# Kernel optimization log

Hardware: AMD Instinct MI355X
Metric: run time of the kernel (lower is better)

Reference implementation:

```python
import math
import jax, jax.numpy as jnp
from jax import lax

D_MODEL = 1024
BATCH = 8
SEQ = 2048
DEPTH = 1
DEC_BATCH = 128
DEC_SEQ = 8

S5_WIDTH = D_MODEL // 2
S5_GROUP = 16
S5_GROUPS = S5_WIDTH // S5_GROUP
S5_STATE = 64
RWKV_WIDTH = D_MODEL - S5_WIDTH
RWKV_HEAD = 64
RWKV_HEADS = RWKV_WIDTH // RWKV_HEAD
W_LORA = 64
A_LORA = 64
G_LORA = 128
RWKV_COLS = 3 * RWKV_WIDTH + W_LORA + A_LORA + G_LORA
IN_COLS = S5_WIDTH + RWKV_COLS
PEER_HEADS = 8
N_KEYS = 128
N_EXPERTS = N_KEYS * N_KEYS
PEER_TOPK = 16
PEER_KEY_DIM = 128
PEER_HALF = PEER_KEY_DIM // 2
PEER_BLOCK = 128
NORM_EPS = 1e-6
GN_EPS = 64e-5


F32 = jnp.float32


def rmsnorm(x, g):
    x32 = x.astype(F32)
    return x32 * lax.rsqrt(jnp.mean(x32 * x32, axis=-1, keepdims=True) + NORM_EPS) * g.astype(F32)


def s5_mixer(u, h_re0, h_im0, a_re, a_im, log_dt, b_re, b_im, c_re, c_im, d_skip, w_glu, b_glu):
    nb, T, _ = u.shape
    u32 = u.astype(F32)
    ug = u32.reshape(nb, T, S5_GROUPS, S5_GROUP)
    dt = jnp.exp(log_dt.astype(F32))[:, None]
    lam_re, lam_im = a_re.astype(F32), a_im.astype(F32)
    mag = jnp.exp(lam_re * dt)
    ang = lam_im * dt
    lb_re, lb_im = mag * jnp.cos(ang), mag * jnp.sin(ang)
    den = lam_re * lam_re + lam_im * lam_im
    n_re, n_im = lb_re - 1.0, lb_im
    coef_re = (n_re * lam_re + n_im * lam_im) / den
    coef_im = (n_im * lam_re - n_re * lam_im) / den
    b_re32, b_im32 = b_re.astype(F32), b_im.astype(F32)
    bb_re = coef_re[..., None] * b_re32 - coef_im[..., None] * b_im32
    bb_im = coef_re[..., None] * b_im32 + coef_im[..., None] * b_re32
    bu_re = jnp.einsum('btgh,gph->tbgp', ug, bb_re)
    bu_im = jnp.einsum('btgh,gph->tbgp', ug, bb_im)
    h_re0, h_im0 = h_re0.astype(F32), h_im0.astype(F32)
    bu_re = bu_re.at[0].add(lb_re * h_re0 - lb_im * h_im0)
    bu_im = bu_im.at[0].add(lb_re * h_im0 + lb_im * h_re0)
    a_re_t = jnp.broadcast_to(lb_re, (T, 1, S5_GROUPS, S5_STATE))
    a_im_t = jnp.broadcast_to(lb_im, (T, 1, S5_GROUPS, S5_STATE))

    def combine(left, right):
        ar1, ai1, br1, bi1 = left
        ar2, ai2, br2, bi2 = right
        return (ar2 * ar1 - ai2 * ai1, ar2 * ai1 + ai2 * ar1,
                ar2 * br1 - ai2 * bi1 + br2, ar2 * bi1 + ai2 * br1 + bi2)

    _, _, hs_re, hs_im = lax.associative_scan(combine, (a_re_t, a_im_t, bu_re, bu_im), axis=0)
    y = (jnp.einsum('ghp,tbgp->btgh', c_re.astype(F32), hs_re)
         - jnp.einsum('ghp,tbgp->btgh', c_im.astype(F32), hs_im))
    y = y.reshape(nb, T, S5_WIDTH) + d_skip.astype(F32) * u32
    y = jax.nn.gelu(y, approximate=False)
    y = y * jax.nn.sigmoid(y @ w_glu + b_glu)
    return y, hs_re[-1], hs_im[-1]


def rwkv7_mixer(p, shift0, S0, mu, w0, w2, a0, a2, g2, k_k, k_a, r_k, gn_w, gn_b):
    nb, T, _ = p.shape
    p = p.astype(F32)
    p_prev = jnp.concatenate([shift0.astype(F32)[:, None, :], p[:, :-1]], axis=1)
    ps = p + (p_prev - p) * mu.astype(F32)
    o1 = RWKV_WIDTH
    r, k, v, w_lo, a_lo, g_lo = jnp.split(
        ps, [o1, 2 * o1, 3 * o1, 3 * o1 + W_LORA, 3 * o1 + W_LORA + A_LORA], axis=-1)
    w_raw = -jax.nn.softplus(-(w0 + jnp.tanh(w_lo) @ w2)) - 0.5
    decay = jnp.exp(-jnp.exp(w_raw))
    a = jax.nn.sigmoid(a0 + a_lo @ a2)
    g = jax.nn.sigmoid(g_lo) @ g2

    def heads(t):
        return t.reshape(nb, T, RWKV_HEADS, RWKV_HEAD)

    kk = heads(k * k_k)
    kk = kk / jnp.maximum(jnp.linalg.norm(kk, axis=-1, keepdims=True), 1e-12)
    k = k * (1.0 + (a - 1.0) * k_a)
    r_h, w_h, k_h, v_h, a_h = heads(r), heads(decay), heads(k), heads(v), heads(a)

    def step(S, inp):
        r_t, w_t, k_t, v_t, kk_t, a_t = inp
        sa = jnp.einsum('bhvk,bhk->bhv', S, -kk_t)
        S = (S * w_t[:, :, None, :] + sa[..., None] * (kk_t * a_t)[:, :, None, :]
             + v_t[..., None] * k_t[:, :, None, :])
        return S, jnp.einsum('bhvk,bhk->bhv', S, r_t)

    xs = (jnp.swapaxes(r_h, 0, 1), jnp.swapaxes(w_h, 0, 1), jnp.swapaxes(k_h, 0, 1),
          jnp.swapaxes(v_h, 0, 1), jnp.swapaxes(kk, 0, 1), jnp.swapaxes(a_h, 0, 1))
    S_T, y = lax.scan(step, S0.astype(F32), xs)
    y = jnp.swapaxes(y, 0, 1)
    mean = jnp.mean(y, axis=-1, keepdims=True)
    var = jnp.mean(jnp.square(y - mean), axis=-1, keepdims=True)
    y = (y - mean) * lax.rsqrt(var + GN_EPS)
    y = y * gn_w.reshape(RWKV_HEADS, RWKV_HEAD) + gn_b.reshape(RWKV_HEADS, RWKV_HEAD)
    y = y + jnp.sum(r_h * k_h * r_k, axis=-1, keepdims=True) * v_h
    y = y.reshape(nb, T, RWKV_WIDTH) * g
    return y, S_T, p[:, -1]


def peer_ffn(h, w_q, keys1, keys2, u_tab, v_tab):
    T = h.shape[0]
    n_blk = -(-T // PEER_BLOCK)
    hb = jnp.pad(h, ((0, n_blk * PEER_BLOCK - T), (0, 0))).reshape(n_blk, PEER_BLOCK, D_MODEL)
    k1 = keys1.astype(F32)
    k2 = keys2.astype(F32)

    def block(xb):
        q = (xb @ w_q).astype(F32).reshape(PEER_BLOCK, PEER_HEADS, 2, PEER_HALF)
        s1 = jnp.einsum('thd,hnd->thn', q[:, :, 0], k1)
        s2 = jnp.einsum('thd,hnd->thn', q[:, :, 1], k2)
        v1, i1 = lax.top_k(s1, PEER_TOPK)
        v2, i2 = lax.top_k(s2, PEER_TOPK)
        cand = (v1[..., :, None] + v2[..., None, :]).reshape(PEER_BLOCK, PEER_HEADS, PEER_TOPK * PEER_TOPK)
        cidx = (i1[..., :, None] * N_KEYS + i2[..., None, :]).reshape(PEER_BLOCK, PEER_HEADS, PEER_TOPK * PEER_TOPK)
        sc, pos = lax.top_k(cand, PEER_TOPK)
        idx = jnp.take_along_axis(cidx, pos, axis=-1)
        gate = jax.nn.softmax(sc, axis=-1)
        act = jax.nn.gelu(jnp.einsum('thkd,td->thk', jnp.take(u_tab, idx, axis=0), xb), approximate=False)
        return jnp.einsum('thk,thkd->td', gate * act, jnp.take(v_tab, idx, axis=0))

    return lax.map(block, hb).reshape(n_blk * PEER_BLOCK, D_MODEL)[:T]


def hybrid_layer(x, c, s5_re, s5_im, wkv, shift, prm):
    nb, T, _ = x.shape
    mod = jax.nn.silu(c.astype(F32)) @ prm["w_ada"] + prm["b_ada"]
    sh1, sc1, ga1, sh2, sc2, ga2 = jnp.split(mod[:, None, :], 6, axis=-1)
    h = rmsnorm(x, prm["norm1_g"]) * (1.0 + sc1) + sh1
    proj = h @ prm["w_in"]
    y_s5, s5_re, s5_im = s5_mixer(proj[..., :S5_WIDTH], s5_re, s5_im, prm["s5_a_re"], prm["s5_a_im"],
                                  prm["s5_log_dt"], prm["s5_b_re"], prm["s5_b_im"], prm["s5_c_re"],
                                  prm["s5_c_im"], prm["s5_d"], prm["w_glu"], prm["b_glu"])
    y_rw, wkv, shift = rwkv7_mixer(proj[..., S5_WIDTH:], shift, wkv, prm["rwkv_mu"], prm["rwkv_w0"],
                                   prm["rwkv_w2"], prm["rwkv_a0"], prm["rwkv_a2"], prm["rwkv_g2"],
                                   prm["rwkv_k_k"], prm["rwkv_k_a"], prm["rwkv_r_k"],
                                   prm["rwkv_gn_w"], prm["rwkv_gn_b"])
    x = x + ga1 * (jnp.concatenate([y_s5, y_rw], axis=-1) @ prm["w_out"])
    h = rmsnorm(x, prm["norm2_g"]) * (1.0 + sc2) + sh2
    ff = peer_ffn(h.reshape(nb * T, D_MODEL), prm["peer_w_q"], prm["peer_keys1"], prm["peer_keys2"],
                  prm["peer_u"], prm["peer_v"]).reshape(nb, T, D_MODEL)
    x = x + ga2 * ff
    return x, s5_re, s5_im, wkv, shift


def setup_inputs(seed: int = 0) -> dict:
    key = jax.random.key(seed)
    ks = iter(jax.random.split(key, 48))

    def nrm(shape, scale):
        return scale * jax.random.normal(next(ks), shape, F32)

    L = DEPTH
    d = D_MODEL
    a_im = jnp.broadcast_to(jnp.pi * jnp.arange(S5_STATE, dtype=F32), (L, S5_GROUPS, S5_STATE))
    return {
        "x_prompt": nrm((BATCH, SEQ, d), 1.0),
        "x_sample": nrm((DEC_BATCH, DEC_SEQ, d), 1.0),
        "state_s5_re": nrm((L, DEC_BATCH, S5_GROUPS, S5_STATE), 0.1),
        "state_s5_im": nrm((L, DEC_BATCH, S5_GROUPS, S5_STATE), 0.1),
        "state_wkv": nrm((L, DEC_BATCH, RWKV_HEADS, RWKV_HEAD, RWKV_HEAD), 0.1),
        "state_shift": nrm((L, DEC_BATCH, RWKV_COLS), 1.0),
        "c_prompt": nrm((BATCH, d), 1.0),
        "c_sample": nrm((DEC_BATCH, d), 1.0),
        "w_ada": nrm((L, d, 6 * d), 0.5 * d ** -0.5),
        "b_ada": nrm((L, 6 * d), 0.01),
        "norm1_g": 1.0 + nrm((L, d), 0.02),
        "norm2_g": 1.0 + nrm((L, d), 0.02),
        "w_in": nrm((L, d, IN_COLS), d ** -0.5),
        "w_out": nrm((L, S5_WIDTH + RWKV_WIDTH, d), (S5_WIDTH + RWKV_WIDTH) ** -0.5),
        "s5_a_re": -0.5 + nrm((L, S5_GROUPS, S5_STATE), 0.01),
        "s5_a_im": a_im + nrm((L, S5_GROUPS, S5_STATE), 0.01),
        "s5_log_dt": jax.random.uniform(next(ks), (L, S5_GROUPS), F32, math.log(1e-3), math.log(1e-1)),
        "s5_b_re": nrm((L, S5_GROUPS, S5_STATE, S5_GROUP), (2 * S5_GROUP) ** -0.5),
        "s5_b_im": nrm((L, S5_GROUPS, S5_STATE, S5_GROUP), (2 * S5_GROUP) ** -0.5),
        "s5_c_re": nrm((L, S5_GROUPS, S5_GROUP, S5_STATE), S5_STATE ** -0.5),
        "s5_c_im": nrm((L, S5_GROUPS, S5_GROUP, S5_STATE), S5_STATE ** -0.5),
        "s5_d": nrm((L, S5_WIDTH), 1.0),
        "w_glu": nrm((L, S5_WIDTH, S5_WIDTH), S5_WIDTH ** -0.5),
        "b_glu": nrm((L, S5_WIDTH), 0.01),
        "rwkv_mu": jax.random.uniform(next(ks), (L, RWKV_COLS), F32, 0.0, 1.0),
        "rwkv_w0": jax.random.uniform(next(ks), (L, RWKV_WIDTH), F32, -6.0, -1.0),
        "rwkv_w2": nrm((L, W_LORA, RWKV_WIDTH), 0.1),
        "rwkv_a0": nrm((L, RWKV_WIDTH), 0.1),
        "rwkv_a2": nrm((L, A_LORA, RWKV_WIDTH), 0.1),
        "rwkv_g2": nrm((L, G_LORA, RWKV_WIDTH), G_LORA ** -0.5),
        "rwkv_k_k": 0.85 + nrm((L, RWKV_WIDTH), 0.05),
        "rwkv_k_a": 1.0 + nrm((L, RWKV_WIDTH), 0.05),
        "rwkv_r_k": nrm((L, RWKV_HEADS, RWKV_HEAD), 0.1),
        "rwkv_gn_w": 1.0 + nrm((L, RWKV_WIDTH), 0.02),
        "rwkv_gn_b": nrm((L, RWKV_WIDTH), 0.01),
        "peer_w_q": nrm((L, d, PEER_HEADS * PEER_KEY_DIM), d ** -0.5),
        "peer_keys1": nrm((L, PEER_HEADS, N_KEYS, PEER_HALF), PEER_HALF ** -0.5),
# ... rest of the reference not shown
```

## Files before the change

kernel.hip:

```cpp
#include <hip/hip_runtime.h>
#include <hip/hip_cooperative_groups.h>
#include <stdint.h>
#include <stdio.h>
#include <string.h>
namespace cg = cooperative_groups;

#ifndef MULTI
#define MULTI 0
#endif
#ifndef DUP
#define DUP -1
#endif

typedef unsigned short bfu;
using bf16x8 = __attribute__((ext_vector_type(8))) short;
using f32x16 = __attribute__((ext_vector_type(16))) float;

constexpr int NTOK = 17408, NPT = 16384, NSQ = 136, DM = 1024, INC = 2304, RC = 1792;
constexpr int O_S5RE_P = 17825792, O_S5IM_P = 17842176, O_WKV_P = 17858560, O_SH_P = 18120704;
constexpr int O_S5RE_S = 18135040, O_S5IM_S = 18397184, O_WKV_S = 18659328, O_SH_S = 22853632;
constexpr float NORM_EPS = 1e-6f, GN_EPS = 64e-5f;
constexpr int NT = 256;
constexpr int LDS_BYTES = 75776;
constexpr int LDS_JOB = LDS_BYTES - 16;
// ... 278 lines not shown
      for (int i = tid; i < 160 * 128; i += NT) {
        const int r = i >> 7, k = i & 127;
        float v = 0.f;
        if (r < 136) { const float c = r < 8 ? p.cp[r * 1024 + kp * 128 + k] : p.cs[(r - 8) * 1024 + kp * 128 + k]; v = c / (1.f + __expf(-c)); }
        sa[r * 136 + k] = f2bf(v);
      }
      __syncthreads();
      const int n0 = slab * 128 + wid * 32;
      f32x16 acc[5];
#pragma unroll
      for (int m = 0; m < 5; ++m)
#pragma unroll
        for (int r = 0; r < 16; ++r) acc[m][r] = 0.f;
#pragma unroll 2
      for (int ks = 0; ks < 8; ++ks) {
        const float* wp = p.w_ada + (size_t)(kp * 128 + ks * 16 + lh * 8) * 6144 + n0 + l31;
        float bw[8];
#pragma unroll
        for (int j = 0; j < 8; ++j) bw[j] = wp[(size_t)j * 6144];
        bf16x8 bfr;
#pragma unroll
        for (int j = 0; j < 8; ++j) bfr[j] = (short)f2bf(bw[j]);
#pragma unroll
        for (int m = 0; m < 5; ++m) {
          const bf16x8 af = *(const bf16x8*)((const unsigned char*)sa + (m * 32 + l31) * 272 + (ks * 16 + lh * 8) * 2);
          acc[m] = __builtin_amdgcn_mfma_f32_32x32x16_bf16(af, bfr, acc[m], 0, 0, 0);
        }
      }
      const float bb = kp == 0 ? p.b_ada[n0 + l31] : 0.f;
      float* mp = p.mod + (size_t)(4 * lh) * 6144 + n0 + l31;
#pragma unroll
      for (int m = 0; m < 5; ++m) {
#pragma unroll
        for (int r = 0; r < 16; ++r) {
          const int row0 = m * 32 + (r & 3) + 8 * (r >> 2);
          if (row0 + 4 * lh < 136) atomicAdd(mp + row0 * 6144, acc[m][r] + bb);
          if ((r & 3) == 3) __builtin_amdgcn_sched_barrier(0);
        }
      }
    }
    __syncthreads();
  }
}

__device__ void phase1(const Params& p, unsigned char* lds) {
  const int ntile = 136 * 18;
  for (int t = blockIdx.x; t < ntile; t += gridDim.x) {
    const int mt = t / 18, nt = t % 18;
    auto al = [&](int row, int k, uint4& o0, uint4& o1, uint4& o2, uint4& o3) {
      const uint4* s_ = (const uint4*)(p.H1 + (size_t)row * 1024 + k);
      o0 = s_[0]; o1 = s_[1]; o2 = s_[2]; o3 = s_[3];
    };
    auto ep = [&](int row, int col, float4 v) {
      *(uint2*)(p.PJ + (size_t)row * INC + col) = make_uint2(pk2(v.x, v.y), pk2(v.z, v.w));
      if (col >= 512) {
        if (row < NPT) { if ((row & 2047) == 2047) *(float4*)(p.out + O_SH_P + (row >> 11) * RC + col - 512) = v; }
        else { const int r = row - NPT; if ((r & 7) == 7) *(float4*)(p.out + O_SH_S + (r >> 3) * RC + col - 512) = v; }
      }
    };
    gemm_tile(mt * 128, nt * 128, 1024, p.WinT, al, ep, lds);
  }
}

struct Cx { float r, i; };
__device__ __forceinline__ Cx cfma(const Cx a, const Cx b, const Cx c) { Cx o; o.r = a.r * b.r - a.i * b.i + c.r; o.i = a.r * b.i + a.i * b.r + c.i; return o; }
using f32x4 = __attribute__((ext_vector_type(4))) float;
constexpr int HIMG = 272;
template <int MT, bool OUT>
__device__ __forceinline__ void s5_chunk(const Params& p, const int tok0, const int nvalid, const int g, Cx (&st)[2], const int Gend,
                                         unsigned char* himg, const int lane) {
  const int c = lane & 31, half = lane >> 5;
  Cx l1[2], l2[2], l3[2], l4[2];
#pragma unroll
  for (int s = 0; s < 2; ++s) {
    const int gp = g * 64 + 32 * s + c;
    l1[s].r = p.lbre[gp]; l1[s].i = p.lbim[gp];
    const Cx z = {0.f, 0.f};
    l2[s] = cfma(l1[s], l1[s], z); l3[s] = cfma(l2[s], l1[s], z); l4[s] = cfma(l2[s], l2[s], z);
  }
  bf16x8 bfr[4];
#pragma unroll
  for (int nt = 0; nt < 4; ++nt) bfr[nt] = *(const bf16x8*)(p.BBh + ((size_t)(g * 128 + 32 * nt + c)) * 16 + 8 * half);
  bf16x8 cfr[4];
  float dsk = 0.f;
  if (OUT) {
#pragma unroll
    for (int ks = 0; ks < 4; ++ks) cfr[ks] = *(const bf16x8*)(p.CCh + ((size_t)(g * 16 + (lane & 15))) * 128 + 32 * ks + 8 * (lane >> 4));
    dsk = p.s5d[g * 16 + (lane & 15)];
  }
  Cx endst[2] = {st[0], st[1]};
#pragma unroll
  for (int mt = 0; mt < MT; ++mt) {
    bf16x8 af;
#pragma unroll
    for (int j = 0; j < 8; ++j) af[j] = 0;
    if (32 * mt + c < nvalid) af = *(const bf16x8*)(p.PJ + (size_t)(tok0 + 32 * mt + c) * INC + g * 16 + 8 * half);
#pragma unroll
    for (int s = 0; s < 2; ++s) {
      f32x16 bre, bim;
#pragma unroll
      for (int r = 0; r < 16; ++r) { bre[r] = 0.f; bim[r] = 0.f; }
      bre = __builtin_amdgcn_mfma_f32_32x32x16_bf16(af, bfr[s], bre, 0, 0, 0);
      bim = __builtin_amdgcn_mfma_f32_32x32x16_bf16(af, bfr[2 + s], bim, 0, 0, 0);
      Cx e[4], pe[4];
#pragma unroll
      for (int q = 0; q < 4; ++q) {
        Cx x; x.r = bre[4 * q]; x.i = bim[4 * q];
#pragma unroll
        for (int i = 1; i < 4; ++i) { Cx b_; b_.r = bre[4 * q + i]; b_.i = bim[4 * q + i]; x = cfma(l1[s], x, b_); bre[4 * q + i] = x.r; bim[4 * q + i] = x.i; }
        e[q] = x;
      }
#pragma unroll
      for (int q = 0; q < 4; ++q) { pe[q].r = __shfl_xor(e[q].r, 32); pe[q].i = __shfl_xor(e[q].i, 32); }
      Cx carry = st[s];
      Cx cin[4];
#pragma unroll
      for (int q = 0; q < 4; ++q) {
        const Cx ee = half ? pe[q] : e[q];
        const Cx eo = half ? e[q] : pe[q];
        const Cx cin_e = carry;
        carry = cfma(l4[s], carry, ee);
        if (8 * mt + 2 * q == Gend) endst[s] = carry;
        const Cx cin_o = carry;
        carry = cfma(l4[s], carry, eo);
        if (8 * mt + 2 * q + 1 == Gend) endst[s] = carry;
        cin[q] = half ? cin_o : cin_e;
      }
      st[s] = carry;
      if (OUT) {
        bfu* hi16 = (bfu*)himg;
#pragma unroll
        for (int q = 0; q < 4; ++q)
#pragma unroll
          for (int i = 0; i < 4; ++i) {
            const Cx lp = i == 0 ? l1[s] : (i == 1 ? l2[s] : (i == 2 ? l3[s] : l4[s]));
            Cx b_; b_.r = bre[4 * q + i]; b_.i = bim[4 * q + i];
            const Cx h = cfma(lp, cin[q], b_);
            const int tl = i + 8 * q + 4 * half;
            hi16[tl * (HIMG / 2) + 32 * s + c] = f2bf(h.r);
            hi16[tl * (HIMG / 2) + 64 + 32 * s + c] = f2bf(h.i);
          }
      }
    }
    if (OUT) {
      __builtin_amdgcn_wave_barrier();
#pragma unroll
      for (int rt = 0; rt < 2; ++rt) {
        f32x4 acc = {0.f, 0.f, 0.f, 0.f};
#pragma unroll
        for (int ks = 0; ks < 4; ++ks) {
          const bf16x8 a_ = *(const bf16x8*)(himg + (16 * rt + (lane & 15)) * HIMG + (32 * ks + 8 * (lane >> 4)) * 2);
          acc = __builtin_amdgcn_mfma_f32_16x16x32_bf16(a_, cfr[ks], acc, 0, 0, 0);
        }
#pragma unroll
        for (int r = 0; r < 4; ++r) {
          const int t = 32 * mt + 16 * rt + 4 * (lane >> 4) + r;
          if (t < nvalid) {
            const float u = bf2f(p.PJ[(size_t)(tok0 + t) * INC + g * 16 + (lane & 15)]);
            p.Y5[(size_t)(tok0 + t) * 512 + g * 16 + (lane & 15)] = gelu_(acc[r] + dsk * u);
          }
        }
      }
      __builtin_amdgcn_wave_barrier();
    }
  }
  st[0] = endst[0]; st[1] = endst[1];
}
__device__ void s5_pass_a(const Params& p) {
  const int lane = threadIdx.x & 63, gw = (blockIdx.x * NT + threadIdx.x) >> 6, nw = (gridDim.x * NT) >> 6;
  for (int job = gw; job < 8 * 32 * 32; job += nw) {
    const int c = job & 31, g = (job >> 5) & 31, b = job >> 10;
    Cx st[2] = {{0.f, 0.f}, {0.f, 0.f}};
    s5_chunk<2, false>(p, b * 2048 + c * 64, 64, g, st, 15, nullptr, lane);
    if (lane < 32) {
      float* e = p.E + (size_t)job * 128;
      e[lane] = st[0].r; e[32 + lane] = st[1].r; e[64 + lane] = st[0].i; e[96 + lane] = st[1].i;
    }
  }
}
__device__ void s5_job_c(const Params& p, int bj, bool prompt, unsigned char* lds) {
  const int lane = threadIdx.x & 63, wid = threadIdx.x >> 6;
  unsigned char* himg = lds + wid * (32 * HIMG);
  const int job = bj * 4 + wid;
  const int cc = lane & 31;
  if (prompt) {
    const int c = job & 31, g = (job >> 5) & 31, b = job >> 10;
    Cx L64[2], st[2];
#pragma unroll
    for (int s = 0; s < 2; ++s) { const int gp = g * 64 + 32 * s + cc; L64[s].r = p.lbLre[gp]; L64[s].i = p.lbLim[gp]; st[s].r = 0.f; st[s].i = 0.f; }
    const float* e = p.E + (size_t)(job - c) * 128;
    for (int j = 0; j < c; ++j) {
      Cx e0, e1;
      e0.r = e[j * 128 + cc]; e1.r = e[j * 128 + 32 + cc]; e0.i = e[j * 128 + 64 + cc]; e1.i = e[j * 128 + 96 + cc];
      st[0] = cfma(L64[0], st[0], e0); st[1] = cfma(L64[1], st[1], e1);
    }
    s5_chunk<2, true>(p, b * 2048 + c * 64, 64, g, st, 15, himg, lane);
    if (c == 31 && lane < 32) {
      float* o = p.out + O_S5RE_P + (b * 32 + g) * 64;
      o[lane] = st[0].r; o[32 + lane] = st[1].r;
      o = p.out + O_S5IM_P + (b * 32 + g) * 64;
      o[lane] = st[0].i; o[32 + lane] = st[1].i;
    }
  } else {
    const int g = job & 31, bs = job >> 5;
    Cx st[2];
    const float* r0 = p.s5re0 + ((size_t)bs * 32 + g) * 64;
    const float* i0 = p.s5im0 + ((size_t)bs * 32 + g) * 64;
    st[0].r = r0[cc]; st[1].r = r0[32 + cc]; st[0].i = i0[cc]; st[1].i = i0[32 + cc];
    s5_chunk<1, true>(p, NPT + bs * 8, 8, g, st, 1, himg, lane);
    if (lane < 32) {
      float* o = p.out + O_S5RE_S + ((size_t)bs * 32 + g) * 64;
      o[lane] = st[0].r; o[32 + lane] = st[1].r;
      o = p.out + O_S5IM_S + ((size_t)bs * 32 + g) * 64;
      o[lane] = st[0].i; o[32 + lane] = st[1].i;
    }
  }
}

__device__ __forceinline__ float tanh_fast(float x) { const float e = __expf(2.f * x); return 1.f - 2.f / (e + 1.f); }
template <int WHICH>
__device__ void lora_tiles(const Params& p, unsigned char* lds) {
  constexpr int base = WHICH == 0 ? 1536 : (WHICH == 1 ? 1600 : 1664);
  const int G_ = (int)gridDim.x;
  for (int t = (((int)blockIdx.x - WHICH * 544) % G_ + G_) % G_; t < 136 * 4; t += G_) {
    const int mt = t >> 2, nt = t & 3;
    auto al = [&](int row, int k, uint4& o0, uint4& o1, uint4& o2, uint4& o3) {
      const bfu* pc = p.PJ + (size_t)row * INC + 512 + base + k;
      const int tt = t_of(row);
      auto one = [&](int i) -> uint4 {
        const uint4 cu = *(const uint4*)(pc + i * 8);
        const float cur[8] = {bflo(cu.x), bfhi(cu.x), bflo(cu.y), bfhi(cu.y), bflo(cu.z), bfhi(cu.z), bflo(cu.w), bfhi(cu.w)};
        float prv[8];
        if (tt == 0) {
          if (row < NPT) {
#pragma unroll
            for (int j = 0; j < 8; ++j) prv[j] = 0.f;
          } else {
            const float4* s0 = (const float4*)(p.shift0 + (size_t)(sq_of(row) - 8) * RC + base + k + i * 8);
            const float4 a = s0[0], b_ = s0[1];
            prv[0] = a.x; prv[1] = a.y; prv[2] = a.z; prv[3] = a.w; prv[4] = b_.x; prv[5] = b_.y; prv[6] = b_.z; prv[7] = b_.w;
          }
        } else {
          const uint4 pu_ = *(const uint4*)(pc - INC + i * 8);
          prv[0] = bflo(pu_.x); prv[1] = bfhi(pu_.x); prv[2] = bflo(pu_.y); prv[3] = bfhi(pu_.y); prv[4] = bflo(pu_.z); prv[5] = bfhi(pu_.z); prv[6] = bflo(pu_.w); prv[7] = bfhi(pu_.w);
        }
        const float4 m0 = *(const float4*)(p.mu + base + k + i * 8), m1 = *(const float4*)(p.mu + base + k + i * 8 + 4);
        const float mm[8] = {m0.x, m0.y, m0.z, m0.w, m1.x, m1.y, m1.z, m1.w};
        float f[8];
#pragma unroll
        for (int j = 0; j < 8; ++j) {
          const float ps = cur[j] + (prv[j] - cur[j]) * mm[j];
          f[j] = WHICH == 0 ? tanh_fast(ps) : (WHICH == 1 ? ps : sigmoidf_(ps));
        }
        return make_uint4(pk2(f[0], f[1]), pk2(f[2], f[3]), pk2(f[4], f[5]), pk2(f[6], f[7]));
      };
      o0 = one(0); o1 = one(1); o2 = one(2); o3 = one(3);
    };
    auto ep = [&](int row, int col, float4 v4) {
      const size_t o = (size_t)row * 512 + col;
      const float v[4] = {v4.x, v4.y, v4.z, v4.w};
      float f[4];
      if (WHICH == 0) {
        const float4 w0 = *(const float4*)(p.w0 + col);
        const float ww[4] = {w0.x, w0.y, w0.z, w0.w};
#pragma unroll
        for (int j = 0; j < 4; ++j) {
          const float z = -(ww[j] + v[j]);
          const float sp = fmaxf(z, 0.f) + __logf(1.f + __expf(-fabsf(z)));
          f[j] = -__expf(-sp - 0.5f);
        }
        *(uint2*)(p.LD + o) = make_uint2(pk2(f[0], f[1]), pk2(f[2], f[3]));
      } else if (WHICH == 1) {
        const float4 a0 = *(const float4*)(p.a0 + col);
        const float aa[4] = {a0.x, a0.y, a0.z, a0.w};
#pragma unroll
        for (int j = 0; j < 4; ++j) f[j] = sigmoidf_(aa[j] + v[j]);
        *(uint2*)(p.AA + o) = make_uint2(pk2(f[0], f[1]), pk2(f[2], f[3]));
      } else {
        *(uint2*)(p.GG + o) = make_uint2(pk2(v[0], v[1]), pk2(v[2], v[3]));
      }
    };
    gemm_tile(mt * 128, nt * 128, WHICH == 2 ? 128 : 64, WHICH == 0 ? p.w2T : (WHICH == 1 ? p.a2T : p.g2T), al, ep, lds);
  }
}
__device__ void phase2(const Params& p, unsigned char* lds) {
  lora_tiles<0>(p, lds);
  lora_tiles<1>(p, lds);
  lora_tiles<2>(p, lds);
  s5_pass_a(p);
}

template <int CTRL>
__device__ __forceinline__ float dppf(float x) { return __uint_as_float((unsigned)__builtin_amdgcn_update_dpp(0, (int)__float_as_uint(x), CTRL, 0xf, 0xf, true)); }
template <int LPR>
__device__ __forceinline__ float red_lpr(float x) {
  x += dppf<0xB1>(x); x += dppf<0x4E>(x);
  if (LPR == 16) { x += dppf<0x141>(x); x += dppf<0x140>(x); }
  return x;
}
struct RwVec { float4 w, kk, b, k, r; };
template <int LPR, bool PROMPT>
__device__ void rwkv_job(const Params& p, int sq, int h, int rg, unsigned char* lds) {
  constexpr int ROWS = NT / LPR, KPL = 64 / LPR, NV = KPL / 4;
  float* Lr = (float*)lds;
  float* Lw = Lr + 17 * 64;
  float* Lk = Lw + 17 * 64;
  float* Lkk = Lk + 17 * 64;
  float* Lb = Lkk + 17 * 64;
  float* Lv = Lb + 17 * 64;
  float* Lyp0 = Lv + 17 * 64;
  const int tid = threadIdx.x;
  constexpr bool prompt = PROMPT;
  constexpr int T = PROMPT ? 2048 : 8;
  const int tokbase = prompt ? sq * 2048 : NPT + (sq - 8) * 8;
  const int row = tid / LPR, kq = tid % LPR;
  const int grow = rg * ROWS + row;
  float S[KPL];
  if (prompt) {
#pragma unroll
    for (int j = 0; j < KPL; ++j) S[j] = 0.f;
  } else {
    const float* s0 = p.wkv0 + (((size_t)(sq - 8) * 8 + h) * 64 + grow) * 64 + kq * KPL;
#pragma unroll
    for (int j = 0; j < NV; ++j) { const float4 v = ((const float4*)s0)[j]; S[j * 4] = v.x; S[j * 4 + 1] = v.y; S[j * 4 + 2] = v.z; S[j * 4 + 3] = v.w; }
  }
  const int tt = tid >> 4, kg = tid & 15, k4 = kg * 4;
  const int hc = h * 64 + k4;
  float mur[4], muk[4], muv[4], kkc[4], kac[4], rkc[4];
#pragma unroll
  for (int j = 0; j < 4; ++j) {
    mur[j] = p.mu[hc + j]; muk[j] = p.mu[512 + hc + j]; muv[j] = p.mu[1024 + hc + j];
    kkc[j] = p.k_k[hc + j]; kac[j] = p.k_a[hc + j]; rkc[j] = p.r_k[hc + j];
  }
  uint2 Acr, Ack, Acv, Aqr, Aqk, Aqv, Ald, Aaa;
  uint2 Bcr, Bck, Bcv, Bqr, Bqk, Bqv, Bld, Baa;
  auto gload = [&](int c0, uint2& cr, uint2& ck, uint2& cv, uint2& qr, uint2& qk, uint2& qv, uint2& ldv, uint2& aav) {
    const int cc0 = PROMPT ? min(c0, T - 16) : 0;
    const int nst = PROMPT ? 16 : 8;
    const int t = cc0 + (tt < nst ? tt : 0);
    const int tok = tokbase + t;
    const bfu* pc = p.PJ + (size_t)tok * INC + 512 + hc;
    const bfu* pp = pc - (t > 0 ? INC : 0);
    cr = *(const uint2*)(pc); ck = *(const uint2*)(pc + 512); cv = *(const uint2*)(pc + 1024);
    qr = *(const uint2*)(pp); qk = *(const uint2*)(pp + 512); qv = *(const uint2*)(pp + 1024);
    ldv = *(const uint2*)(p.LD + (size_t)tok * 512 + hc);
    aav = *(const uint2*)(p.AA + (size_t)tok * 512 + hc);
  };
  auto store_y = [&](int c0, const float* Lyp) {
    constexpr int nst = PROMPT ? 16 : 8;
    for (int i = tid; i < nst * ROWS; i += NT) {
      const int s = i / ROWS, rr = i % ROWS;
      const float4* yp = (const float4*)(Lyp + (size_t)i * LPR);
      float y = 0.f;
#pragma unroll
      for (int j = 0; j < LPR / 4; ++j) { const float4 v = yp[j]; y += (v.x + v.y) + (v.z + v.w); }
      p.out[(size_t)(tokbase + c0 + s) * 1024 + 512 + h * 64 + rg * ROWS + rr] = y;
    }
  };
  auto process = [&](int c0, int par, uint2& cr, uint2& ck, uint2& cv, uint2& qr, uint2& qk, uint2& qv, uint2& ldv, uint2& aav) {
    float* Lyp = Lyp0 + par * (16 * NT);
    constexpr int nst = PROMPT ? 16 : 8;
    const bool act = PROMPT ? true : (tt < nst);
    const int t = c0 + (act ? tt : 0);
    const int tok = tokbase + t;
    {
      float pr[4], pk_[4], pv_[4];
      if (t == 0) {
        if (prompt) {
#pragma unroll
          for (int j = 0; j < 4; ++j) pr[j] = pk_[j] = pv_[j] = 0.f;
        } else {
          const float* s0 = p.shift0 + (size_t)(sq - 8) * RC + hc;
#pragma unroll
          for (int j = 0; j < 4; ++j) { pr[j] = s0[j]; pk_[j] = s0[512 + j]; pv_[j] = s0[1024 + j]; }
        }
      } else {
        pr[0] = bflo(qr.x); pr[1] = bfhi(qr.x); pr[2] = bflo(qr.y); pr[3] = bfhi(qr.y);
        pk_[0] = bflo(qk.x); pk_[1] = bfhi(qk.x); pk_[2] = bflo(qk.y); pk_[3] = bfhi(qk.y);
        pv_[0] = bflo(qv.x); pv_[1] = bfhi(qv.x); pv_[2] = bflo(qv.y); pv_[3] = bfhi(qv.y);
      }
      const float c_r[4] = {bflo(cr.x), bfhi(cr.x), bflo(cr.y), bfhi(cr.y)};
      const float c_k[4] = {bflo(ck.x), bfhi(ck.x), bflo(ck.y), bfhi(ck.y)};
      const float c_v[4] = {bflo(cv.x), bfhi(cv.x), bflo(cv.y), bfhi(cv.y)};
      const float ld4[4] = {bflo(ldv.x), bfhi(ldv.x), bflo(ldv.y), bfhi(ldv.y)};
      const float aa4[4] = {bflo(aav.x), bfhi(aav.x), bflo(aav.y), bfhi(aav.y)};
      float r4[4], kx4[4], v4[4], w4[4], kk4[4];
      float ssq = 0.f, bon = 0.f;
#pragma unroll
      for (int j = 0; j < 4; ++j) {
        r4[j] = c_r[j] + (pr[j] - c_r[j]) * mur[j];
        const float kx = c_k[j] + (pk_[j] - c_k[j]) * muk[j];
        v4[j] = c_v[j] + (pv_[j] - c_v[j]) * muv[j];
        w4[j] = __expf(ld4[j]);
        kk4[j] = kx * kkc[j];
        ssq += kk4[j] * kk4[j];
        kx4[j] = kx * (1.f + (aa4[j] - 1.f) * kac[j]);
        bon += r4[j] * kx4[j] * rkc[j];
      }
      ssq = red_lpr<16>(ssq); bon = red_lpr<16>(bon);
      const float inv = rsqrtf(fmaxf(ssq, 1e-24f));
      __syncthreads();
      if (act) {
        *(float4*)(Lr + tt * 64 + k4) = make_float4(r4[0], r4[1], r4[2], r4[3]);
        *(float4*)(Lw + tt * 64 + k4) = make_float4(w4[0], w4[1], w4[2], w4[3]);
        *(float4*)(Lk + tt * 64 + k4) = make_float4(kx4[0], kx4[1], kx4[2], kx4[3]);
        *(float4*)(Lkk + tt * 64 + k4) = make_float4(kk4[0] * inv, kk4[1] * inv, kk4[2] * inv, kk4[3] * inv);
        *(float4*)(Lb + tt * 64 + k4) = make_float4(kk4[0] * inv * aa4[0], kk4[1] * inv * aa4[1], kk4[2] * inv * aa4[2], kk4[3] * inv * aa4[3]);
        *(float4*)(Lv + tt * 64 + k4) = make_float4(v4[0], v4[1], v4[2], v4[3]);
        (rg == 0 ? p.BON : p.BONX)[(size_t)tok * 8 + h] = bon;
      }
    }
    __syncthreads();
    if (PROMPT) store_y(max(c0 - 16, 0), Lyp0 + (par ^ 1) * (16 * NT));
    gload(c0 + 32, cr, ck, cv, qr, qk, qv, ldv, aav);
    {
      auto ldvec = [&](int s, int j) -> RwVec {
        RwVec v;
        const int o = s * 64 + kq * KPL + j * 4;
        v.w = *(const float4*)(Lw + o); v.kk = *(const float4*)(Lkk + o); v.b = *(const float4*)(Lb + o);
        v.k = *(const float4*)(Lk + o); v.r = *(const float4*)(Lr + o);
        return v;
      };
      RwVec cur[NV];
      float vcur;
#pragma unroll
      for (int j = 0; j < NV; ++j) cur[j] = ldvec(0, j);
      vcur = Lv[grow];
      for (int s = 0; s < nst; ++s) {
        RwVec nxt[NV];
        float vnx;
#pragma unroll
        for (int j = 0; j < NV; ++j) nxt[j] = ldvec(s + 1, j);
        vnx = Lv[(s + 1) * 64 + grow];
        float sa0 = 0.f, sa1 = 0.f;
#pragma unroll
        for (int j = 0; j < NV; ++j) {
          sa0 += S[j * 4] * cur[j].kk.x; sa1 += S[j * 4 + 1] * cur[j].kk.y;
          sa0 += S[j * 4 + 2] * cur[j].kk.z; sa1 += S[j * 4 + 3] * cur[j].kk.w;
        }
        float tq[KPL];
#pragma unroll
        for (int j = 0; j < NV; ++j) {
          tq[j * 4] = S[j * 4] * cur[j].w.x + vcur * cur[j].k.x;
          tq[j * 4 + 1] = S[j * 4 + 1] * cur[j].w.y + vcur * cur[j].k.y;
          tq[j * 4 + 2] = S[j * 4 + 2] * cur[j].w.z + vcur * cur[j].k.z;
          tq[j * 4 + 3] = S[j * 4 + 3] * cur[j].w.w + vcur * cur[j].k.w;
        }
        float sa = -red_lpr<LPR>(sa0 + sa1);
        float y0 = 0.f, y1 = 0.f;
#pragma unroll
        for (int j = 0; j < NV; ++j) {
          S[j * 4] = tq[j * 4] + sa * cur[j].b.x;
          S[j * 4 + 1] = tq[j * 4 + 1] + sa * cur[j].b.y;
          S[j * 4 + 2] = tq[j * 4 + 2] + sa * cur[j].b.z;
          S[j * 4 + 3] = tq[j * 4 + 3] + sa * cur[j].b.w;
          y0 += S[j * 4] * cur[j].r.x; y1 += S[j * 4 + 1] * cur[j].r.y;
          y0 += S[j * 4 + 2] * cur[j].r.z; y1 += S[j * 4 + 3] * cur[j].r.w;
        }
        Lyp[(s * ROWS + row) * LPR + kq] = y0 + y1;
#pragma unroll
        for (int j = 0; j < NV; ++j) cur[j] = nxt[j];
        vcur = vnx;
      }
    }
  };
  gload(0, Acr, Ack, Acv, Aqr, Aqk, Aqv, Ald, Aaa);
  gload(16, Bcr, Bck, Bcv, Bqr, Bqk, Bqv, Bld, Baa);
  for (int c0 = 0; c0 < T; c0 += 32) {
    process(c0, 0, Acr, Ack, Acv, Aqr, Aqk, Aqv, Ald, Aaa);
    if (PROMPT) process(c0 + 16, 1, Bcr, Bck, Bcv, Bqr, Bqk, Bqv, Bld, Baa);
  }
  __syncthreads();
  {
    const int lastc = ((T - 1) >> 4) << 4;
    store_y(lastc, Lyp0 + ((lastc >> 4) & 1) * (16 * NT));
  }
  {
    float* so = p.out + (prompt ? O_WKV_P + (((size_t)sq * 8 + h) * 64 + grow) * 64 : O_WKV_S + (((size_t)(sq - 8) * 8 + h) * 64 + grow) * 64) + kq * KPL;
#pragma unroll
    for (int j = 0; j < NV; ++j) ((float4*)so)[j] = make_float4(S[j * 4], S[j * 4 + 1], S[j * 4 + 2], S[j * 4 + 3]);
  }
  __syncthreads();
}
__device__ void rwkv_post(const Params& p) {
  const int tid = threadIdx.x;
  const int h = (tid >> 4) & 7, kg = tid & 15, k4 = kg * 4, hc = h * 64 + k4;
  float muv[4], gnw[4], gnb[4];
#pragma unroll
  for (int j = 0; j < 4; ++j) { muv[j] = p.mu[1024 + hc + j]; gnw[j] = p.gn_w[hc + j]; gnb[j] = p.gn_b[hc + j]; }
  for (int it = blockIdx.x; it < NTOK / 2; it += gridDim.x) {
    const int tok = it * 2 + (tid >> 7);
    const int t = t_of(tok);
    const bfu* pc = p.PJ + (size_t)tok * INC + 512 + 1024 + hc;
    const uint2 cv = *(const uint2*)pc;
    float pv_[4];
    if (t == 0) {
      if (tok < NPT) { pv_[0] = pv_[1] = pv_[2] = pv_[3] = 0.f; }
      else { const float* s0 = p.shift0 + (size_t)(sq_of(tok) - 8) * RC + 1024 + hc; pv_[0] = s0[0]; pv_[1] = s0[1]; pv_[2] = s0[2]; pv_[3] = s0[3]; }
    } else {
      const uint2 qv = *(const uint2*)(pc - INC);
      pv_[0] = bflo(qv.x); pv_[1] = bfhi(qv.x); pv_[2] = bflo(qv.y); pv_[3] = bfhi(qv.y);
    }
    const float c_v[4] = {bflo(cv.x), bfhi(cv.x), bflo(cv.y), bfhi(cv.y)};
    float* yp = p.out + (size_t)tok * 1024 + 512 + hc;
    const float4 y4 = *(const float4*)yp;
    const float mean = red_lpr<16>(y4.x + y4.y + y4.z + y4.w) * (1.f / 64.f);
    const float dd[4] = {y4.x - mean, y4.y - mean, y4.z - mean, y4.w - mean};
    const float rstd = rsqrtf(red_lpr<16>(dd[0] * dd[0] + dd[1] * dd[1] + dd[2] * dd[2] + dd[3] * dd[3]) * (1.f / 64.f) + GN_EPS);
    const float bon = p.BON[(size_t)tok * 8 + h];
    const uint2 gv = *(const uint2*)(p.GG + (size_t)tok * 512 + hc);
    const float g4[4] = {bflo(gv.x), bfhi(gv.x), bflo(gv.y), bfhi(gv.y)};
    float o4[4];
#pragma unroll
    for (int j = 0; j < 4; ++j) {
      const float v = c_v[j] + (pv_[j] - c_v[j]) * muv[j];
      o4[j] = (dd[j] * rstd * gnw[j] + gnb[j] + bon * v) * g4[j];
    }
    *(uint2*)(p.CAT + (size_t)tok * 1024 + 512 + hc) = make_uint2(pk2(o4[0], o4[1]), pk2(o4[2], o4[3]));
  }
}

#ifndef P3MODE
#define P3MODE 0
#endif
__device__ void phase3(const Params& p, unsigned char* lds, int cw = 0, int mode = 0) {
  volatile int* jb = (volatile int*)(lds + LDS_JOB);
  for (;;) {
    __syncthreads();
    if (threadIdx.x == 0) *jb = (int)atomicAdd(&p.bar[cw], 1u);
    __syncthreads();
    const int j = *jb;
    if (j >= 256) break;
    if (mode != 1) rwkv_job<16, true>(p, j >> 5, (j >> 2) & 7, j & 3, lds);
  }
  for (;;) {
    __syncthreads();
    if (threadIdx.x == 0) *jb = (int)atomicAdd(&p.bar[cw + 1], 1u);
    __syncthreads();
    const int j = *jb;
    if (j >= 4096) break;
    if (j < 2048) { if (mode != 2) s5_job_c(p, j, true, lds); }
    else if (j < 3072) { const int q = j - 2048; if (mode != 1) rwkv_job<4, false>(p, 8 + (q >> 3), q & 7, 0, lds); }
    else { if (mode != 2) s5_job_c(p, j - 3072, false, lds); }
  }
}

__device__ void phase4a(const Params& p, unsigned char* lds) {
  rwkv_post(p);
  {
    auto al = [&](int row, int k, uint4& o0, uint4& o1, uint4& o2, uint4& o3) {
      const float4* s = (const float4*)(p.Y5 + (size_t)row * 512 + k);
      auto one = [&](int i) -> uint4 { const float4 a = s[i * 2], b = s[i * 2 + 1]; return make_uint4(pk2(a.x, a.y), pk2(a.z, a.w), pk2(b.x, b.y), pk2(b.z, b.w)); };
      o0 = one(0); o1 = one(1); o2 = one(2); o3 = one(3);
    };
    auto ep = [&](int row, int col, float4 v) {
      const float4 y = *(const float4*)(p.Y5 + (size_t)row * 512 + col), bg = *(const float4*)(p.b_glu + col);
      *(uint2*)(p.CAT + (size_t)row * 1024 + col) = make_uint2(pk2(y.x * sigmoidf_(v.x + bg.x), y.y * sigmoidf_(v.y + bg.y)), pk2(y.z * sigmoidf_(v.z + bg.z), y.w * sigmoidf_(v.w + bg.w)));
    };
    tiles_with_half_tail(4, 8, [&](int m0, int n0) { gemm_tile_t<128>(m0, n0, 512, p.WgluT, al, ep, lds); },
                         [&](int m0, int n0) { gemm_tile_t<64>(m0, n0, 512, p.WgluT, al, ep, lds); });
  }
}
__device__ void phase4b(const Params& p, unsigned char* lds) {
  auto al = [&](int row, int k, uint4& o0, uint4& o1, uint4& o2, uint4& o3) {
    const uint4* s_ = (const uint4*)(p.CAT + (size_t)row * 1024 + k);
    o0 = s_[0]; o1 = s_[1]; o2 = s_[2]; o3 = s_[3];
  };
  auto ep = [&](int row, int col, float4 v) {
    const int sq = sq_of(row);
    const float4 x = *(const float4*)(xrow(p, row) + col), g = *(const float4*)(p.mod + (size_t)sq * 6144 + 2048 + col);
    *(float4*)(p.X1 + (size_t)row * 1024 + col) = make_float4(x.x + g.x * v.x, x.y + g.y * v.y, x.z + g.z * v.z, x.w + g.w * v.w);
  };
  tiles_with_half_tail(8, 8, [&](int m0, int n0) { gemm_tile_t<128>(m0, n0, 1024, p.WoutT, al, ep, lds); },
                       [&](int m0, int n0) { gemm_tile_t<64>(m0, n0, 1024, p.WoutT, al, ep, lds); });
}
template <bool FROMX>
__device__ void norm_rows(const Params& p, const float* __restrict__ gsrc, int sh_off, bfu* __restrict__ dst) {
  const int lane = threadIdx.x & 63, gw = (blockIdx.x * NT + threadIdx.x) >> 6, nw = (gridDim.x * NT) >> 6;
  for (int tok = gw; tok < NTOK; tok += nw) {
    const float* xr = FROMX ? xrow(p, tok) : p.X1 + (size_t)tok * 1024;
    const float* md = p.mod + (size_t)sq_of(tok) * 6144 + sh_off;
    float4 v[4];
    float s = 0.f;
#pragma unroll
    for (int i = 0; i < 4; ++i) { const float4 a = *(const float4*)(xr + lane * 16 + i * 4); v[i] = a; s += a.x * a.x + a.y * a.y + a.z * a.z + a.w * a.w; }
#pragma unroll
    for (int o = 32; o > 0; o >>= 1) s += __shfl_xor(s, o);
    const float rs = rsqrtf(s * (1.f / 1024.f) + NORM_EPS);
    float f[16];
#pragma unroll
    for (int i = 0; i < 4; ++i) {
      const int k = lane * 16 + i * 4;
      const float4 g4 = *(const float4*)(gsrc + k), sh = *(const float4*)(md + k), sc = *(const float4*)(md + 1024 + k);
      const float4 a = v[i];
      f[i * 4 + 0] = a.x * rs * g4.x * (1.f + sc.x) + sh.x;
      f[i * 4 + 1] = a.y * rs * g4.y * (1.f + sc.y) + sh.y;
      f[i * 4 + 2] = a.z * rs * g4.z * (1.f + sc.z) + sh.z;
      f[i * 4 + 3] = a.w * rs * g4.w * (1.f + sc.w) + sh.w;
    }
    uint4* d = (uint4*)(dst + (size_t)tok * 1024 + lane * 16);
    d[0] = make_uint4(pk2(f[0], f[1]), pk2(f[2], f[3]), pk2(f[4], f[5]), pk2(f[6], f[7]));
    d[1] = make_uint4(pk2(f[8], f[9]), pk2(f[10], f[11]), pk2(f[12], f[13]), pk2(f[14], f[15]));
  }
}
__device__ void phase0b(const Params& p) { norm_rows<true>(p, p.n1g, 0, p.H1); }
__device__ void phase5a(const Params& p) { norm_rows<false>(p, p.n2g, 3072, p.H2); }
__device__ void phase5b(const Params& p, unsigned char* lds) {
  auto al = [&](int row, int k, uint4& o0, uint4& o1, uint4& o2, uint4& o3) {
    const uint4* s = (const uint4*)(p.H2 + (size_t)row * 1024 + k);
    o0 = s[0]; o1 = s[1]; o2 = s[2]; o3 = s[3];
  };
  auto ep = [&](int row, int col, float4 v) { *(uint2*)(p.Q + (size_t)row * 1024 + col) = make_uint2(pk2(v.x, v.y), pk2(v.z, v.w)); };
  tiles_with_half_tail(8, 8, [&](int m0, int n0) { gemm_tile_t<128>(m0, n0, 1024, p.WqT, al, ep, lds); },
                       [&](int m0, int n0) { gemm_tile_t<64>(m0, n0, 1024, p.WqT, al, ep, lds); });
}

__device__ __forceinline__ void ins16(float (&L)[16], float x) {
#pragma unroll
  for (int j = 0; j < 16; ++j) { const float hi = fmaxf(L[j], x); x = fminf(L[j], x); L[j] = hi; }
}
__device__ __forceinline__ void ce_desc(float& a, float& b) { const float hi = fmaxf(a, b), lo = fminf(a, b); a = hi; b = lo; }
__device__ __forceinline__ void sort16_desc(float (&a)[16]) {
#pragma unroll
  for (int k = 2; k <= 16; k <<= 1)
#pragma unroll
    for (int j = k >> 1; j > 0; j >>= 1)
#pragma unroll
      for (int i = 0; i < 16; ++i) {
        const int l = i ^ j;
        if (l > i) {
          if ((i & k) == 0) ce_desc(a[i], a[l]);
          else ce_desc(a[l], a[i]);
        }
      }
}
__device__ __forceinline__ void merge16_desc(float (&L)[16], const float (&T)[16]) {
#pragma unroll
  for (int i = 0; i < 16; ++i) L[i] = fmaxf(L[i], T[15 - i]);
#pragma unroll
  for (int j = 8; j > 0; j >>= 1)
#pragma unroll
    for (int i = 0; i < 16; ++i) { const int l = i ^ j; if (l > i) ce_desc(L[i], L[l]); }
}
__device__ __forceinline__ void peer_side_top16(const Params& p, const bfu* __restrict__ keys, int tok, int h, int side, int lane, float (&L)[16]) {
  const int l31 = lane & 31, lh = lane >> 5;
  bf16x8 bq[4];
#pragma unroll
  for (int ks = 0; ks < 4; ++ks) bq[ks] = *(const bf16x8*)(p.Q + (size_t)tok * 1024 + h * 128 + side * 64 + ks * 16 + lh * 8);
#pragma unroll
  for (int nt = 0; nt < 4; ++nt) {
    f32x16 acc;
#pragma unroll
    for (int r = 0; r < 16; ++r) acc[r] = 0.f;
#pragma unroll
    for (int ks = 0; ks < 4; ++ks) {
      const bf16x8 ak = *(const bf16x8*)(keys + ((size_t)(h * 128 + nt * 32 + l31)) * 64 + ks * 16 + lh * 8);
      acc = __builtin_amdgcn_mfma_f32_32x32x16_bf16(ak, bq[ks], acc, 0, 0, 0);
    }
    float V[16];
#pragma unroll
    for (int r = 0; r < 16; ++r) {
      const unsigned n = (unsigned)(nt * 32 + (r & 3) + 8 * (r >> 2)) + 4u * (unsigned)lh;
      V[r] = __uint_as_float((__float_as_uint(acc[r]) & ~127u) | n);
    }
    sort16_desc(V);
    if (nt == 0) {
#pragma unroll
      for (int j = 0; j < 16; ++j) L[j] = V[j];
    } else merge16_desc(L, V);
  }
  float P[16];
#pragma unroll
  for (int j = 0; j < 16; ++j) P[j] = __shfl_xor(L[j], 32);
  merge16_desc(L, P);
}
__device__ void phase6(const Params& p, unsigned char* lds) {
  const int tid = threadIdx.x, lane = tid & 63, wid = tid >> 6;
  unsigned char* ib = lds + wid * (64 * 36);
  const int gw = (blockIdx.x * NT + tid) >> 6, nw = (gridDim.x * NT) >> 6;
  for (int job = gw; job < (NTOK / 32) * 8; job += nw) {
    const int tile = job >> 3, h = job & 7;
    const int tok = tile * 32 + (lane & 31);
    float L1[16], L2[16];
    peer_side_top16(p, p.K1, tok, h, 0, lane, L1);
    peer_side_top16(p, p.K2, tok, h, 1, lane, L2);
    {
      unsigned* iw = (unsigned*)(ib + lane * 36);
#pragma unroll
      for (int q = 0; q < 4; ++q) {
        iw[q] = (__float_as_uint(L1[q * 4]) & 127u) | ((__float_as_uint(L1[q * 4 + 1]) & 127u) << 8) | ((__float_as_uint(L1[q * 4 + 2]) & 127u) << 16) | ((__float_as_uint(L1[q * 4 + 3]) & 127u) << 24);
        iw[4 + q] = (__float_as_uint(L2[q * 4]) & 127u) | ((__float_as_uint(L2[q * 4 + 1]) & 127u) << 8) | ((__float_as_uint(L2[q * 4 + 2]) & 127u) << 16) | ((__float_as_uint(L2[q * 4 + 3]) & 127u) << 24);
      }
    }
    float C[16];
    {
      auto cand = [&](int i, int j) -> float {
        const float v = __uint_as_float(__float_as_uint(L1[i]) & ~127u) + __uint_as_float(__float_as_uint(L2[j]) & ~127u);
        return __uint_as_float((__float_as_uint(v) & ~255u) | (unsigned)(i * 16 + j));
      };
      float R[16];
#pragma unroll
      for (int j = 0; j < 16; ++j) { C[j] = cand(0, j); R[j] = j < 8 ? cand(1, j) : -3.0e38f; }
      merge16_desc(C, R);
      R[0] = cand(2, 0); R[1] = cand(2, 1); R[2] = cand(2, 2); R[3] = cand(2, 3); R[4] = cand(2, 4);
      R[5] = cand(3, 0); R[6] = cand(3, 1); R[7] = cand(3, 2); R[8] = cand(3, 3);
      R[9] = cand(4, 0); R[10] = cand(4, 1); R[11] = cand(4, 2);
      R[12] = cand(5, 0); R[13] = cand(5, 1); R[14] = cand(6, 0); R[15] = cand(6, 1);
      sort16_desc(R);
      merge16_desc(C, R);
      R[0] = cand(7, 0); R[1] = cand(7, 1);
#pragma unroll
      for (int i = 8; i < 16; ++i) R[i - 6] = cand(i, 0);
#pragma unroll
      for (int j = 10; j < 16; ++j) R[j] = -3.0e38f;
      sort16_desc(R);
      merge16_desc(C, R);
    }
    __builtin_amdgcn_wave_barrier();
    const float m = __uint_as_float(__float_as_uint(C[0]) & ~255u);
    float e[16], sum = 0.f;
    unsigned idx[16];
#pragma unroll
    for (int j = 0; j < 16; ++j) {
      const unsigned cb = __float_as_uint(C[j]);
      e[j] = __expf(__uint_as_float(cb & ~255u) - m);
      sum += e[j];
      const unsigned i1 = ib[lane * 36 + ((cb >> 4) & 15u)], i2 = ib[lane * 36 + 16 + (cb & 15u)];
      idx[j] = i1 * 128u + i2;
    }
    const float inv = 1.f / sum;
    if (lane < 32) {
      uint4* eo = (uint4*)(p.EI + (size_t)tok * 128 + h * 16);
      float4* go = (float4*)(p.EG + (size_t)tok * 128 + h * 16);
#pragma unroll
      for (int q = 0; q < 4; ++q) {
        eo[q] = make_uint4(idx[q * 4], idx[q * 4 + 1], idx[q * 4 + 2], idx[q * 4 + 3]);
        go[q] = make_float4(e[q * 4] * inv, e[q * 4 + 1] * inv, e[q * 4 + 2] * inv, e[q * 4 + 3] * inv);
      }
    }
    __builtin_amdgcn_wave_barrier();
  }
}

typedef float v32f __attribute__((ext_vector_type(32)));
typedef float v2f __attribute__((ext_vector_type(2)));
typedef unsigned v6u __attribute__((ext_vector_type(6)));
typedef __bf16 v2bf __attribute__((ext_vector_type(2)));
typedef __bf16 v32bf __attribute__((ext_vector_type(32)));
__device__ __forceinline__ v32f unpack_fp6(const uint4 a, const uint2 b) {
  v6u w; w[0] = a.x; w[1] = a.y; w[2] = a.z; w[3] = a.w; w[4] = b.x; w[5] = b.y;
  return __builtin_amdgcn_cvt_scalef32_pk32_f32_fp6(w, 1.0f);
}
__device__ void phase7(const Params& p) {
  const int lane = threadIdx.x & 63, l31 = lane & 31, half = lane >> 5;
  const int gw = (blockIdx.x * NT + threadIdx.x) >> 6, nw = (gridDim.x * NT) >> 6;
  for (int tok = gw; tok < NTOK; tok += nw) {
    unsigned hp16[16];
    {
      const uint2* hp = (const uint2*)(p.H2 + (size_t)tok * 1024 + l31 * 4);
#pragma unroll
      for (int i = 0; i < 8; ++i) { const uint2 a = hp[i * 32]; hp16[i * 2] = a.x; hp16[i * 2 + 1] = a.y; }
    }
    const unsigned ei0 = p.EI[(size_t)tok * 128 + lane] & 16383u, ei1 = p.EI[(size_t)tok * 128 + 64 + lane] & 16383u;
    const float eg0 = p.EG[(size_t)tok * 128 + lane] * p.SV[ei0], eg1 = p.EG[(size_t)tok * 128 + 64 + lane] * p.SV[ei1];
    const float su0 = p.SU[ei0], su1 = p.SU[ei1];
    float ff[32];
#pragma unroll
    for (int j = 0; j < 32; ++j) ff[j] = 0.f;
#pragma unroll 1
    for (int grp = 0; grp < 16; ++grp) {
      const unsigned eiv = grp < 8 ? ei0 : ei1;
      const float egv = grp < 8 ? eg0 : eg1;
      const float suv = grp < 8 ? su0 : su1;
      const int lb = (grp & 7) * 8;
      uint4 ua[4], va[4];
#pragma unroll
      for (int i = 0; i < 4; ++i) {
        const unsigned id = (unsigned)__shfl((int)eiv, lb + 2 * i + half);
// ... 196 lines not shown
```

Before: 1.333 ms.

## Double-buffer RWKV staging vectors to overlap stage prep with sequential scan

Restructures the RWKV-7 recurrence job so per-chunk token vectors (r, w, k, kk, b, v) are written into two alternating LDS buffers. The next chunk's preparation and global prefetch now run right after the current chunk's scan. Y partial sums are reduced per wavefront from a single buffer. This cuts the number of __syncthreads per 16-token chunk from two to one and lets staging overlap the scan, at the cost of more LDS and a trickier buffer-reuse ordering.

```diff
diff --git a/kernel.hip b/kernel.hip
--- a/kernel.hip
+++ b/kernel.hip
@@ -604,13 +604,9 @@
 template <int LPR, bool PROMPT>
 __device__ void rwkv_job(const Params& p, int sq, int h, int rg, unsigned char* lds) {
   constexpr int ROWS = NT / LPR, KPL = 64 / LPR, NV = KPL / 4;
-  float* Lr = (float*)lds;
-  float* Lw = Lr + 17 * 64;
-  float* Lk = Lw + 17 * 64;
-  float* Lkk = Lk + 17 * 64;
-  float* Lb = Lkk + 17 * 64;
-  float* Lv = Lb + 17 * 64;
-  float* Lyp0 = Lv + 17 * 64;
+  constexpr int VA = 17 * 64, VSZ = 6 * VA;
+  float* V0 = (float*)lds;
+  float* Lyp = V0 + 2 * VSZ;
   const int tid = threadIdx.x;
   constexpr bool prompt = PROMPT;
   constexpr int T = PROMPT ? 2048 : 8;
@@ -648,22 +644,25 @@
     ldv = *(const uint2*)(p.LD + (size_t)tok * 512 + hc);
     aav = *(const uint2*)(p.AA + (size_t)tok * 512 + hc);
   };
-  auto store_y = [&](int c0, const float* Lyp) {
+  auto store_y_w = [&](int c0) {
     constexpr int nst = PROMPT ? 16 : 8;
-    for (int i = tid; i < nst * ROWS; i += NT) {
-      const int s = i / ROWS, rr = i % ROWS;
-      const float4* yp = (const float4*)(Lyp + (size_t)i * LPR);
+    constexpr int RW = 64 / LPR;
+    const int w_ = tid >> 6, ln = tid & 63;
+    for (int q = ln; q < RW * nst; q += 64) {
+      const int s = q / RW, rr = w_ * RW + q % RW;
+      const float4* yp = (const float4*)(Lyp + (size_t)(s * ROWS + rr) * LPR);
       float y = 0.f;
 #pragma unroll
       for (int j = 0; j < LPR / 4; ++j) { const float4 v = yp[j]; y += (v.x + v.y) + (v.z + v.w); }
       p.out[(size_t)(tokbase + c0 + s) * 1024 + 512 + h * 64 + rg * ROWS + rr] = y;
     }
   };
-  auto process = [&](int c0, int par, uint2& cr, uint2& ck, uint2& cv, uint2& qr, uint2& qk, uint2& qv, uint2& ldv, uint2& aav) {
-    float* Lyp = Lyp0 + par * (16 * NT);
+  auto stage_write = [&](int c0, int vb, uint2& cr, uint2& ck, uint2& cv, uint2& qr, uint2& qk, uint2& qv, uint2& ldv, uint2& aav) {
+    float* Lr = V0 + vb * VSZ; float* Lw = Lr + VA; float* Lk = Lw + VA; float* Lkk = Lk + VA; float* Lb = Lkk + VA; float* Lv = Lb + VA;
     constexpr int nst = PROMPT ? 16 : 8;
     const bool act = PROMPT ? true : (tt < nst);
-    const int t = c0 + (act ? tt : 0);
+    const int cc0 = PROMPT ? min(c0, T - 16) : 0;
+    const int t = cc0 + (act ? tt : 0);
     const int tok = tokbase + t;
     {
       float pr[4], pk_[4], pv_[4];
@@ -701,7 +700,6 @@
       }
       ssq = red_lpr<16>(ssq); bon = red_lpr<16>(bon);
       const float inv = rsqrtf(fmaxf(ssq, 1e-24f));
-      __syncthreads();
       if (act) {
         *(float4*)(Lr + tt * 64 + k4) = make_float4(r4[0], r4[1], r4[2], r4[3]);
         *(float4*)(Lw + tt * 64 + k4) = make_float4(w4[0], w4[1], w4[2], w4[3]);
@@ -712,9 +710,10 @@
         (rg == 0 ? p.BON : p.BONX)[(size_t)tok * 8 + h] = bon;
       }
     }
-    __syncthreads();
-    if (PROMPT) store_y(max(c0 - 16, 0), Lyp0 + (par ^ 1) * (16 * NT));
-    gload(c0 + 32, cr, ck, cv, qr, qk, qv, ldv, aav);
+  };
+  auto seqrun = [&](int vb) {
+    const float* Lr = V0 + vb * VSZ; const float* Lw = Lr + VA; const float* Lk = Lw + VA; const float* Lkk = Lk + VA; const float* Lb = Lkk + VA; const float* Lv = Lb + VA;
+    constexpr int nst = PROMPT ? 16 : 8;
     {
       auto ldvec = [&](int s, int j) -> RwVec {
         RwVec v;
@@ -768,14 +767,21 @@
   };
   gload(0, Acr, Ack, Acv, Aqr, Aqk, Aqv, Ald, Aaa);
   gload(16, Bcr, Bck, Bcv, Bqr, Bqk, Bqv, Bld, Baa);
+  __syncthreads();
+  stage_write(0, 0, Acr, Ack, Acv, Aqr, Aqk, Aqv, Ald, Aaa);
+  gload(32, Acr, Ack, Acv, Aqr, Aqk, Aqv, Ald, Aaa);
+  __syncthreads();
   for (int c0 = 0; c0 < T; c0 += 32) {
-    process(c0, 0, Acr, Ack, Acv, Aqr, Aqk, Aqv, Ald, Aaa);
-    if (PROMPT) process(c0 + 16, 1, Bcr, Bck, Bcv, Bqr, Bqk, Bqv, Bld, Baa);
-  }
-  __syncthreads();
-  {
-    const int lastc = ((T - 1) >> 4) << 4;
-    store_y(lastc, Lyp0 + ((lastc >> 4) & 1) * (16 * NT));
+    seqrun(0);
+    if (PROMPT) { stage_write(c0 + 16, 1, Bcr, Bck, Bcv, Bqr, Bqk, Bqv, Bld, Baa); gload(c0 + 48, Bcr, Bck, Bcv, Bqr, Bqk, Bqv, Bld, Baa); }
+    store_y_w(c0);
+    __syncthreads();
+    if (PROMPT) {
+      seqrun(1);
+      stage_write(c0 + 32, 0, Acr, Ack, Acv, Aqr, Aqk, Aqv, Ald, Aaa); gload(c0 + 64, Acr, Ack, Acv, Aqr, Aqk, Aqv, Ald, Aaa);
+      store_y_w(c0 + 16);
+      __syncthreads();
+    }
   }
   {
     float* so = p.out + (prompt ? O_WKV_P + (((size_t)sq * 8 + h) * 64 + grow) * 64 : O_WKV_S + (((size_t)(sq - 8) * 8 + h) * 64 + grow) * 64) + kq * KPL;
```

Result: no change. 1.309 ms (-1.8%).
